# Optimization experiments

Hardware: AMD Instinct MI355X
Metric: run time of the kernel (lower is better)

The kernel has to match this reference:

```python
import math, functools
import jax
import jax.numpy as jnp
from jax import lax
import numpy as np

D_MODEL = 1024
BATCH = 4
SEQ = 8192
DEPTH = 4

CTX_LEN = 256
GRID_W = 64
N_MIXERS = 4
GROUP_W = D_MODEL // N_MIXERS
D_MIX = N_MIXERS * GROUP_W
HEAD_DIM = 64
N_HEADS = GROUP_W // HEAD_DIM
CHUNK = 64
CONV_W = 3
EPS = 1e-6
D_FF = 2816
N_MOD = 9
GLA_RANK = 16
GLA_NORMALISER = 16.0
SSD_STATE = 64
SSD_GROUPS = 2
SSD_CONV_CH = GROUP_W + 2 * SSD_GROUPS * SSD_STATE
S5_CH = 16
S5_GROUPS = GROUP_W // S5_CH
S5_STATE = 64
GLA_COLS = 4 * GROUP_W + 2 * GLA_RANK
SSD_COLS = SSD_CONV_CH + GROUP_W + 2 * N_HEADS
MLSTM_COLS = 4 * GROUP_W + 4 * N_HEADS
S5_COLS = GROUP_W
IN_COLS = GLA_COLS + SSD_COLS + MLSTM_COLS + S5_COLS


def _rmsnorm(t, g):
    tf = t.astype(jnp.float32)
    return (tf * lax.rsqrt(jnp.mean(tf * tf, axis=-1, keepdims=True) + EPS)).astype(t.dtype) * g


def _modnorm(t, m, j, g):
    return _rmsnorm(t, g) * (1.0 + m[:, :, 3 * j + 1]) + m[:, :, 3 * j]


def _gated_add(t, m, j, y, weight):
    return t + (weight * m[:, :, 3 * j + 2] * y).astype(t.dtype)


def _swiglu(h, w_in, w_out):
    gate, up = jnp.split(h @ w_in, 2, axis=-1)
    return (jax.nn.silu(gate) * up) @ w_out


def _split(p, sizes):
    idx = [int(i) for i in np.cumsum(sizes)[:-1]]
    return jnp.split(p, idx, axis=-1)


def _heads(t, n=N_HEADS):
    b, l, _ = t.shape
    return t.reshape(b, l, n, -1).transpose(0, 2, 1, 3)


def _merge(t):
    b, h, l, d = t.shape
    return t.transpose(0, 2, 1, 3).reshape(b, l, h * d)


def _head_rmsnorm(o, g):
    o = o * lax.rsqrt(jnp.mean(o * o, axis=-1, keepdims=True) + EPS)
    return _merge(o) * g


def _dwconv(t, w, bias):
    y = lax.conv_general_dilated(t, w.astype(t.dtype)[:, None, :], window_strides=(1,), padding='SAME',
                                 dimension_numbers=('NWC', 'WIO', 'NWC'), feature_group_count=t.shape[-1])
    return y + bias


def _to_col_major(t, rows):
    b, l, ch = t.shape
    return t.reshape(b, rows, GRID_W, ch).transpose(0, 2, 1, 3).reshape(b, l, ch)


def _to_row_major(t, rows):
    b, l, ch = t.shape
    return t.reshape(b, GRID_W, rows, ch).transpose(0, 2, 1, 3).reshape(b, l, ch)


def _to_chunks(t):
    b, h, l = t.shape[:3]
    return jnp.moveaxis(t.reshape((b, h, l // CHUNK, CHUNK) + t.shape[3:]), 2, 0)


def _from_chunks(t):
    t = jnp.moveaxis(t, 0, 2)
    return t.reshape(t.shape[:2] + (-1,) + t.shape[4:])


def _causal_mask():
    return jnp.tril(jnp.ones((CHUNK, CHUNK), dtype=bool))


def _flip_time(t, reverse):
    return jnp.flip(t, axis=2) if reverse else t


def _bidirectional(runs, ctx_ins, lat_ins):
    out_c, out_l = [], []
    for d in range(2):
        rev = d == 1
        oc, state = runs[d](tuple(_flip_time(t, rev) for t in ctx_ins[d]), None)
        ol, _ = runs[d](tuple(_flip_time(t, rev) for t in lat_ins[d]), state)
        out_c.append(_flip_time(oc, rev))
        out_l.append(_flip_time(ol, rev))
    return out_c[0] + out_c[1], out_l[0] + out_l[1]


def _gla_run(inp, state):
    q, k, v, g = inp
    if state is None:
        state = jnp.zeros(q.shape[:2] + (q.shape[-1], v.shape[-1]), jnp.float32)
    mask = _causal_mask()

    def step(s, blk):
        qc, kc, vc, gc = blk
        b = jnp.cumsum(gc, axis=2)
        q_t = qc * jnp.exp(b)
        att = jnp.where(mask, jnp.einsum('bhtd,bhsd->bhts', q_t, kc * jnp.exp(-b)), 0.0)
        o = jnp.einsum('bhts,bhsv->bhtv', att, vc) + jnp.einsum('bhtd,bhdv->bhtv', q_t, s)
        b_last = b[:, :, -1:, :]
        s = jnp.exp(b_last[:, :, 0])[..., None] * s + jnp.einsum('bhsd,bhsv->bhdv', kc * jnp.exp(b_last - b), vc)
        return s, o

    s, o = lax.scan(step, state, tuple(_to_chunks(t) for t in inp))
    return _from_chunks(o), s


def _gla_mixer(pc, px, w_lr2, b_lr2, g_out):
    def prep(p):
        q, k, v, r, lr_f, lr_b = _split(p, [GROUP_W, GROUP_W, GROUP_W, GROUP_W, GLA_RANK, GLA_RANK])
        q = _heads(q) * HEAD_DIM ** -0.5
        k, v = _heads(k), _heads(v)
        ins = tuple((q, k, v, _heads(jax.nn.log_sigmoid(lr @ w_lr2[d] + b_lr2[d]) / GLA_NORMALISER))
                    for d, lr in enumerate((lr_f, lr_b)))
        return ins, r

    ins_c, r_c = prep(pc)
    ins_x, r_x = prep(px)
    o_c, o_x = _bidirectional((_gla_run, _gla_run), ins_c, ins_x)
    return (_head_rmsnorm(o_c, g_out) * jax.nn.silu(r_c), _head_rmsnorm(o_x, g_out) * jax.nn.silu(r_x))


def _ssd_run(inp, state):
    c_in, b_in, xdt, a = inp
    if state is None:
        state = jnp.zeros(b_in.shape[:2] + (b_in.shape[-1], xdt.shape[-1]), jnp.float32)
    mask = _causal_mask()

    def step(s, blk):
        cc, bc, xc, ac = blk
        cum = jnp.cumsum(ac, axis=-1)
        decay = jnp.exp(jnp.where(mask, cum[..., :, None] - cum[..., None, :], -jnp.inf))
        scores = jnp.einsum('bhtn,bhsn->bhts', cc, bc) * decay
        y = (jnp.einsum('bhts,bhsp->bhtp', scores, xc)
             + jnp.exp(cum)[..., None] * jnp.einsum('bhtn,bhnp->bhtp', cc, s))
        w = jnp.exp(cum[..., -1:] - cum)[..., None]
        s = jnp.exp(cum[..., -1])[..., None, None] * s + jnp.einsum('bhsn,bhsp->bhnp', bc * w, xc)
        return s, y

    s, y = lax.scan(step, state, tuple(_to_chunks(t) for t in inp))
    return _from_chunks(y), s


def _ssd_mixer(pc, px, conv_w, conv_b, a_log, dt_bias, d_skip, g_out):
    hpg = N_HEADS // SSD_GROUPS
    neg_a = -jnp.exp(a_log.astype(jnp.float32))

    def prep(p):
        b, l, _ = p.shape
        xbc, z, dt = _split(p, [SSD_CONV_CH, GROUP_W, 2 * N_HEADS])
        xs, bm, cm = _split(jax.nn.silu(_dwconv(xbc, conv_w, conv_b)),
                            [GROUP_W, SSD_GROUPS * SSD_STATE, SSD_GROUPS * SSD_STATE])
        xs = _heads(xs)
        bm = jnp.repeat(_heads(bm, SSD_GROUPS), hpg, axis=1)
        cm = jnp.repeat(_heads(cm, SSD_GROUPS), hpg, axis=1)
        dt = jax.nn.softplus(dt.reshape(b, l, 2, N_HEADS) + dt_bias).transpose(2, 0, 3, 1)
        ins = tuple((cm, bm, xs * dt[d][..., None], dt[d] * neg_a[d][:, None]) for d in range(2))
        return ins, xs, z

    ins_c, xs_c, z_c = prep(pc)
    ins_x, xs_x, z_x = prep(px)
    o_c, o_x = _bidirectional((_ssd_run, _ssd_run), ins_c, ins_x)

    def out(o, xs, z):
        return _rmsnorm(_merge(o + d_skip[:, None, None] * xs) * jax.nn.silu(z), g_out)

    return out(o_c, xs_c, z_c), out(o_x, xs_x, z_x)


def _mlstm_run(inp, state):
    q, k, v, ig, lf = inp
    if state is None:
        bh = q.shape[:2]
        state = (jnp.zeros(bh + (q.shape[-1], v.shape[-1]), jnp.float32),
                 jnp.zeros(bh + (q.shape[-1],), jnp.float32),
                 jnp.zeros(bh, jnp.float32))
    mask = _causal_mask()

    def step(carry, blk):
        c_s, n_s, m_s = carry
        qc, kc, vc, ic, fc = blk
        f_cum = jnp.cumsum(fc, axis=-1)
        log_intra = jnp.where(mask, f_cum[..., :, None] - f_cum[..., None, :] + ic[..., None, :], -jnp.inf)
        log_inter = f_cum + m_s[..., None]
        m = jnp.maximum(log_inter, jnp.max(log_intra, axis=-1))
        w = jnp.einsum('bhtd,bhsd->bhts', qc, kc) * jnp.exp(log_intra - m[..., None])
        w_inter = jnp.exp(log_inter - m)
        num = jnp.einsum('bhts,bhsv->bhtv', w, vc) + w_inter[..., None] * jnp.einsum('bhtd,bhdv->bhtv', qc, c_s)
        den = jnp.sum(w, axis=-1) + w_inter * jnp.einsum('bhtd,bhd->bht', qc, n_s)
        h = num / jnp.maximum(jnp.abs(den), jnp.exp(-m))[..., None]
        m_new = m[..., -1]
        decay = jnp.exp(f_cum[..., -1] + m_s - m_new)
        k_w = kc * jnp.exp(f_cum[..., -1:] - f_cum + ic - m_new[..., None])[..., None]
        c_s = decay[..., None, None] * c_s + jnp.einsum('bhsd,bhsv->bhdv', k_w, vc)
        n_s = decay[..., None] * n_s + jnp.sum(k_w, axis=2)
        return (c_s, n_s, m_new), h

    final, h = lax.scan(step, state, tuple(_to_chunks(t) for t in inp))
    return _from_chunks(h), final


def _mlstm_mixer(pc, px, conv_w, conv_b, gate_bias, g_out):
    def prep(p):
        b, l, _ = p.shape
        qk, v, o, gates = _split(p, [2 * GROUP_W, GROUP_W, GROUP_W, 4 * N_HEADS])
        q, k = jnp.split(jax.nn.silu(_dwconv(qk, conv_w, conv_b)), 2, axis=-1)
        q, k, v = _heads(q), _heads(k) * HEAD_DIM ** -0.5, _heads(v)
        g = (gates.reshape(b, l, 2, 2, N_HEADS) + gate_bias).transpose(2, 3, 0, 4, 1)
        ins = tuple((q, k, v, g[d, 0], jax.nn.log_sigmoid(g[d, 1])) for d in range(2))
        return ins, o

    ins_c, o_c = prep(pc)
    ins_x, o_x = prep(px)
    h_c, h_x = _bidirectional((_mlstm_run, _mlstm_run), ins_c, ins_x)
    return (_head_rmsnorm(h_c, g_out) * jax.nn.sigmoid(o_c), _head_rmsnorm(h_x, g_out) * jax.nn.sigmoid(o_x))


def _s5_discretise(a_re, a_im, log_step, b_re, b_im):
    a_re = jnp.minimum(a_re.astype(jnp.float32), -1e-4)
    a_im = a_im.astype(jnp.float32)
    b_re, b_im = b_re.astype(jnp.float32), b_im.astype(jnp.float32)
    step = jnp.exp(log_step.astype(jnp.float32))[:, None]
    mag = jnp.exp(a_re * step)
    abar_re, abar_im = mag * jnp.cos(a_im * step), mag * jnp.sin(a_im * step)
    den = a_re * a_re + a_im * a_im
    nr, ni = abar_re - 1.0, abar_im
    coef_re = (nr * a_re + ni * a_im) / den
    coef_im = (ni * a_re - nr * a_im) / den
# ... rest of the reference not shown
```

## Files before the change

### kernel.hip

```cpp
#include <hip/hip_runtime.h>
#include <hip/hip_cooperative_groups.h>
#include <cstdio>
namespace cg = cooperative_groups;

#define LAS __attribute__((address_space(3)))
typedef unsigned short bf16_t;
typedef short bf16x8 __attribute__((ext_vector_type(8)));
typedef float f32x4 __attribute__((ext_vector_type(4)));
typedef unsigned u32x4 __attribute__((ext_vector_type(4)));
typedef unsigned u32x2 __attribute__((ext_vector_type(2)));
typedef LAS unsigned char* lds_t;

constexpr int DM = 1024, NB = 4, SEQ = 8192, DEPTH = 4, CTXL = 256;
constexpr int NLAT = NB * SEQ, NCTX = NB * CTXL, NT = NLAT + NCTX;
constexpr int DFF = 2816, NIN = 3128, NINP = 3328;
constexpr int GLA_Q = 0, GLA_K = 256, GLA_V = 512, GLA_R = 768;
constexpr int SSD_X = 1056, SSD_B = 1312, SSD_C = 1440, SSD_Z = 1568;
constexpr int ML_Q = 1832, ML_V = 2344, ML_O = 2600;
constexpr int S50 = 2872;
constexpr int PGW = 96;
constexpr float EPS = 1e-6f;

constexpr size_t SZ_WFI = (size_t)DEPTH * 2 * 5632 * 1024 * 2;
constexpr size_t SZ_WFO = (size_t)DEPTH * 2 * 1024 * 2816 * 2;
// ... 495 lines not shown
    const int d = tid & 63, o = tid >> 6;
    float wreg[16];
#pragma unroll
    for (int r = 0; r < 16; ++r) wreg[r] = P.in[I_GLAW][(size_t)((l * 2 + dir) * 16 + r) * 256 + h * 64 + d];
    const float bias = P.in[I_GLAB][(l * 2 + dir) * 256 + h * 64 + d];
    for (int i = tid; i < 9216 / 4; i += 512) ((LAS unsigned*)ST)[i] = 0u;
    f32x4 sacc[2] = {(f32x4){0.f, 0.f, 0.f, 0.f}, (f32x4){0.f, 0.f, 0.f, 0.f}};
    const int tm = wid >> 1, tn0 = (wid & 1) * 2;
    __syncthreads();
    u32x4 q8, k8, v8; f32x4 lr4 = (f32x4){0.f, 0.f, 0.f, 0.f};
#define GLA_ISSUE(cc_) do { const int sg_ = (cc_) >= 4, c_ = sg_ ? (cc_) - 4 : (cc_), L_ = sg_ ? SEQ : CTXL; const int t_ = tid >> 3, c8_ = tid & 7; const int lp_ = c_ * 64 + t_, p_ = dir ? (L_ - 1 - lp_) : lp_; \
        const bf16_t* pr_ = PB + (size_t)tok_row(sg_, b, p_, false) * NINP + h * 64 + c8_ * 8; \
        q8 = *(const u32x4*)(pr_ + GLA_Q); k8 = *(const u32x4*)(pr_ + GLA_K); v8 = *(const u32x4*)(pr_ + GLA_V); \
        { const int t2_ = (tid & 255) >> 2, r4_ = tid & 3; const int lp2_ = c_ * 64 + t2_, p2_ = dir ? (L_ - 1 - lp2_) : lp2_; \
            lr4 = *(const f32x4*)(PG + (size_t)tok_row(sg_, b, p2_, false) * PGW + dir * 16 + r4_ * 4); } } while (0)
    GLA_ISSUE(0);
#pragma unroll 1
    for (int cc = 0; cc < 132; ++cc) {
        {
            const int seg = cc >= 4, c = seg ? cc - 4 : cc, L = seg ? SEQ : CTXL;
            asm volatile("s_waitcnt vmcnt(0)" ::: "memory");
            {
                const int t = tid >> 3, c8 = tid & 7;
                *(LAS u32x4*)(QR + t * LDT + c8 * 16) = q8; *(LAS u32x4*)(KR + t * LDT + c8 * 16) = k8;
#pragma unroll
                for (int i = 0; i < 4; ++i) { *(LAS bf16_t*)(VT + (c8 * 8 + 2 * i) * LDT + t * 2) = (bf16_t)(v8[i] & 0xffffu); *(LAS bf16_t*)(VT + (c8 * 8 + 2 * i + 1) * LDT + t * 2) = (bf16_t)(v8[i] >> 16); }
                if (tid < 256) { const int t2 = tid >> 2, r4 = tid & 3; *(LAS f32x4*)(LR + t2 * 16 + r4 * 4) = lr4; }
            }
            __syncthreads();
            if (cc + 1 < 132) GLA_ISSUE(cc + 1);
            float bl[8]; float run = 0.f;
#pragma unroll
            for (int i = 0; i < 8; ++i) {
                const int t = o * 8 + i; float dot = bias;
#pragma unroll
                for (int r4 = 0; r4 < 4; ++r4) { const f32x4 x = *(const LAS f32x4*)(LR + t * 16 + r4 * 4); dot += x[0] * wreg[4 * r4] + x[1] * wreg[4 * r4 + 1] + x[2] * wreg[4 * r4 + 2] + x[3] * wreg[4 * r4 + 3]; }
                run += logsigf_(dot) * (1.0f / 16.0f); bl[i] = run;
            }
            TOT[o * 64 + d] = run;
            __syncthreads();
            {
                float pre = 0.f, tot = 0.f;
#pragma unroll
                for (int o2 = 0; o2 < 8; ++o2) { const float v = TOT[o2 * 64 + d]; if (o2 < o) pre += v; tot += v; }
                float kw[8]; const float et = __expf(tot);
#pragma unroll
                for (int i = 0; i < 8; ++i) {
                    const int t = o * 8 + i; const float bb = pre + bl[i]; const float enb = __expf(-bb);
                    const float qv = bf2f(*(const LAS bf16_t*)(QR + t * LDT + d * 2)), kv = bf2f(*(const LAS bf16_t*)(KR + t * LDT + d * 2));
                    *(LAS bf16_t*)(QT + t * LDT + d * 2) = f2bf(qv * 0.125f * __expf(bb));
                    *(LAS bf16_t*)(KT + t * LDT + d * 2) = f2bf(kv * enb);
                    kw[i] = kv * (et * enb);
                }
                u32x4 w; w.x = cvt_pk_bf16(kw[0], kw[1]); w.y = cvt_pk_bf16(kw[2], kw[3]); w.z = cvt_pk_bf16(kw[4], kw[5]); w.w = cvt_pk_bf16(kw[6], kw[7]);
                *(LAS u32x4*)(KWT + d * LDT + o * 16) = w;
                if (o == 0) DEC[d] = et;
            }
            __syncthreads();
            f32x4 oacc[2];
#pragma unroll
            for (int i = 0; i < 2; ++i) {
                const int tn = tn0 + i; f32x4 a = (f32x4){0.f, 0.f, 0.f, 0.f};
                mma_tile<true, 2, LDT, LDT>(a, QT, tm * 16, KT, tn * 16, fr, fq);
                const int t = tm * 16 + fr, s0 = tn * 16 + fq * 4;
#pragma unroll
                for (int jx = 0; jx < 4; ++jx) a[jx] = (s0 + jx <= t) ? a[jx] : 0.f;
                u32x2 w; w.x = cvt_pk_bf16(a[0], a[1]); w.y = cvt_pk_bf16(a[2], a[3]);
                *(LAS u32x2*)(ATT + t * LDT + s0 * 2) = w;
                oacc[i] = (f32x4){0.f, 0.f, 0.f, 0.f};
                mma_tile<true, 2, LDT, LDT>(oacc[i], QT, tm * 16, ST, tn * 16, fr, fq);
            }
            __syncthreads();
            {
                const int t = tm * 16 + fr; const int lp = c * 64 + t, p = dir ? (L - 1 - lp) : lp;
                bf16_t* orow = OUT + (size_t)tok_row(seg, b, p, false) * 1024 + 0 + h * 64;
#pragma unroll
                for (int i = 0; i < 2; ++i) {
                    const int tn = tn0 + i;
                    mma_tile<true, 2, LDT, LDT>(oacc[i], ATT, tm * 16, VT, tn * 16, fr, fq);
                    u32x2 w; w.x = cvt_pk_bf16(oacc[i][0], oacc[i][1]); w.y = cvt_pk_bf16(oacc[i][2], oacc[i][3]);
                    *(u32x2*)(orow + tn * 16 + fq * 4) = w;
                }
                const f32x4 dv = *(const LAS f32x4*)(DEC + tm * 16 + fq * 4);
#pragma unroll
                for (int i = 0; i < 2; ++i) {
                    const int tn = tn0 + i;
                    sacc[i] *= dv;
                    mma_tile<false, 2, LDT, LDT>(sacc[i], KWT, tm * 16, VT, tn * 16, fr, fq);
                    u32x2 w; w.x = cvt_pk_bf16(sacc[i][0], sacc[i][1]); w.y = cvt_pk_bf16(sacc[i][2], sacc[i][3]);
                    *(LAS u32x2*)(ST + (tn * 16 + fr) * LDT + (tm * 16 + fq * 4) * 2) = w;
                }
            }
            __syncthreads();
        }
    }
}

__device__ __forceinline__ void scan_ssd(CPR P, int l, int b, int h, int dir, lds_t lds) {
    const int tid = opaque_tid(), lane = tid & 63, wid = tid >> 6, fr = lane & 15, fq = lane >> 4;
    const bf16_t* PB = (const bf16_t*)(P.ws + WS_PB); const float* PG = (const float*)(P.ws + WS_PG);
    bf16_t* OUT = (bf16_t*)(P.ws + (dir ? WS_H2 : WS_H));
    lds_t CM = lds, BM = lds + 9216, XT = lds + 18432, BWT = lds + 27648, SC = lds + 36864, ST = lds + 46080, XS = lds + 55296, RAW = lds + 64512;
    LAS float* CUM = (LAS float*)(lds + 90912); LAS float* DTV = (LAS float*)(lds + 91168); LAS float* EWV = (LAS float*)(lds + 91424);
    constexpr int RS = 400;
    const int d = tid & 63, o = tid >> 6, g2 = h >> 1;
    const float* cw = P.in[I_SSDCW] + (size_t)l * 3 * 512; const float* cb = P.in[I_SSDCB] + (size_t)l * 512;
    const int chv[3] = {h * 64 + d, 256 + g2 * 64 + d, 384 + g2 * 64 + d};
    float w0[3], w1[3], w2[3], wb[3];
#pragma unroll
    for (int g = 0; g < 3; ++g) { w0[g] = cw[(dir ? 2 : 0) * 512 + chv[g]]; w1[g] = cw[512 + chv[g]]; w2[g] = cw[(dir ? 0 : 2) * 512 + chv[g]]; wb[g] = cb[chv[g]]; }
    const float dtb = P.in[I_SSDDTB][(l * 2 + dir) * 4 + h], nega = -__expf(P.in[I_SSDALOG][(l * 2 + dir) * 4 + h]), dsk = P.in[I_SSDD][l * 4 + h]; const float dskv = dir == 0 ? dsk : 0.f;
    for (int i = tid; i < 9216 / 4; i += 512) ((LAS unsigned*)ST)[i] = 0u;
    f32x4 sacc[2] = {(f32x4){0.f, 0.f, 0.f, 0.f}, (f32x4){0.f, 0.f, 0.f, 0.f}};
    const int tm = wid >> 1, tn0 = (wid & 1) * 2;
    __syncthreads();
    u32x4 rw[4]; float dtraw = 0.f;
#define SSD_LD(dst_, lp_) do { int lpp_ = (lp_); lpp_ = lpp_ < 0 ? 0 : (lpp_ >= L_ ? L_ - 1 : lpp_); const int p_ = dir ? (L_ - 1 - lpp_) : lpp_; \
        const int col_ = cgp_ == 0 ? SSD_X + h * 64 : (cgp_ == 1 ? SSD_B + g2 * 64 : SSD_C + g2 * 64); dst_ = *(const u32x4*)(PB + (size_t)tok_row(sg_, b, p_, true) * NINP + col_ + c8_ * 8); } while (0)
#define SSD_ISSUE(cc_) do { const int sg_ = (cc_) >= 4, c_ = sg_ ? (cc_) - 4 : (cc_), L_ = sg_ ? SEQ : CTXL; \
        _Pragma("unroll") for (int k_ = 0; k_ < 3; ++k_) { const int idx_ = tid + 512 * k_; const int rr_ = idx_ / 24, rem_ = idx_ % 24, cgp_ = rem_ >> 3, c8_ = rem_ & 7; SSD_LD(rw[k_], c_ * 64 + rr_); } \
        { const int th_ = tid % 48; const int rr_ = th_ / 24, rem_ = th_ % 24, cgp_ = rem_ >> 3, c8_ = rem_ & 7; SSD_LD(rw[3], c_ * 64 + (rr_ ? 64 : -1)); } \
        { const int lp_ = c_ * 64 + lane, p_ = dir ? (L_ - 1 - lp_) : lp_; dtraw = PG[(size_t)tok_row(sg_, b, p_, true) * PGW + 32 + dir * 4 + h]; } } while (0)
    SSD_ISSUE(0);
#pragma unroll 1
    for (int cc = 0; cc < 132; ++cc) {
        {
            const int seg = cc >= 4, c = seg ? cc - 4 : cc, L = seg ? SEQ : CTXL;
            asm volatile("s_waitcnt vmcnt(0)" ::: "memory");
            {
#pragma unroll
                for (int k = 0; k < 3; ++k) { const int idx = tid + 512 * k; const int rr = idx / 24, rem = idx % 24, cgp = rem >> 3, c8 = rem & 7; *(LAS u32x4*)(RAW + (rr + 1) * RS + cgp * 128 + c8 * 16) = rw[k]; }
                if (tid < 48) { const int rr = tid / 24, rem = tid % 24, cgp = rem >> 3, c8 = rem & 7; const int lph = c * 64 + (rr ? 64 : -1);
                    *(LAS u32x4*)(RAW + (rr ? 65 : 0) * RS + cgp * 128 + c8 * 16) = (lph >= 0 && lph < L) ? rw[3] : (u32x4){0u, 0u, 0u, 0u}; }
            }
            if (wid == 0) { const float dt = softplusf_(dtraw + dtb);
                const float cum = wave_scan_add(dt * nega, lane); DTV[lane] = dt; CUM[lane] = cum;
                const float clv = __int_as_float(__builtin_amdgcn_readlane(__float_as_int(cum), 63)); EWV[lane] = __expf(clv - cum); }
            __syncthreads();
            if (cc + 1 < 132) SSD_ISSUE(cc + 1);
            {
                const float cl = CUM[63];
                float xt[8], bw[8];
#pragma unroll
                for (int g = 0; g < 3; ++g) {
                    float prev = bf2f(*(const LAS bf16_t*)(RAW + (o * 8 + 0) * RS + g * 128 + d * 2)), cur = bf2f(*(const LAS bf16_t*)(RAW + (o * 8 + 1) * RS + g * 128 + d * 2));
#pragma unroll
                    for (int i = 0; i < 8; ++i) {
                        const int t = o * 8 + i; const float nxt = bf2f(*(const LAS bf16_t*)(RAW + (t + 2) * RS + g * 128 + d * 2)); const float dtv_ = DTV[t], ewv_ = EWV[t];
                        const float v = siluf_(w0[g] * prev + w1[g] * cur + w2[g] * nxt + wb[g]); prev = cur; cur = nxt;
                        if (g == 0) { *(LAS bf16_t*)(XS + t * LDT + d * 2) = f2bf(v); xt[i] = v * dtv_; }
                        else if (g == 1) { *(LAS bf16_t*)(BM + t * LDT + d * 2) = f2bf(v); bw[i] = v * ewv_; }
                        else { *(LAS bf16_t*)(CM + t * LDT + d * 2) = f2bf(v); }
                    }
                }
                u32x4 w; w.x = cvt_pk_bf16(xt[0], xt[1]); w.y = cvt_pk_bf16(xt[2], xt[3]); w.z = cvt_pk_bf16(xt[4], xt[5]); w.w = cvt_pk_bf16(xt[6], xt[7]);
                *(LAS u32x4*)(XT + d * LDT + o * 16) = w;
                w.x = cvt_pk_bf16(bw[0], bw[1]); w.y = cvt_pk_bf16(bw[2], bw[3]); w.z = cvt_pk_bf16(bw[4], bw[5]); w.w = cvt_pk_bf16(bw[6], bw[7]);
                *(LAS u32x4*)(BWT + d * LDT + o * 16) = w;
            }
            __syncthreads();
            f32x4 yacc[2];
            {
                const int t = tm * 16 + fr; const float ct = CUM[t]; const float ect = __expf(ct);
#pragma unroll
                for (int i = 0; i < 2; ++i) {
                    const int tn = tn0 + i; f32x4 a = (f32x4){0.f, 0.f, 0.f, 0.f};
                    mma_tile<true, 2, LDT, LDT>(a, CM, tm * 16, BM, tn * 16, fr, fq);
                    const int s0 = tn * 16 + fq * 4; const f32x4 cs = *(const LAS f32x4*)(CUM + s0);
#pragma unroll
                    for (int jx = 0; jx < 4; ++jx) a[jx] = (s0 + jx <= t) ? a[jx] * __expf(ct - cs[jx]) : 0.f;
                    u32x2 w; w.x = cvt_pk_bf16(a[0], a[1]); w.y = cvt_pk_bf16(a[2], a[3]);
                    *(LAS u32x2*)(SC + t * LDT + s0 * 2) = w;
                    yacc[i] = (f32x4){0.f, 0.f, 0.f, 0.f};
                    mma_tile<true, 2, LDT, LDT>(yacc[i], CM, tm * 16, ST, tn * 16, fr, fq);
                    yacc[i] *= ect;
                }
            }
            __syncthreads();
            {
                const int t = tm * 16 + fr; const int lp = c * 64 + t, p = dir ? (L - 1 - lp) : lp;
                bf16_t* orow = OUT + (size_t)tok_row(seg, b, p, true) * 1024 + 256 + h * 64;
#pragma unroll
                for (int i = 0; i < 2; ++i) {
                    const int tn = tn0 + i, p0 = tn * 16 + fq * 4;
                    mma_tile<true, 2, LDT, LDT>(yacc[i], SC, tm * 16, XT, tn * 16, fr, fq);
                    {
                        const u32x2 xs = *(const LAS u32x2*)(XS + t * LDT + p0 * 2);
                        yacc[i][0] += dskv * bflo(xs.x); yacc[i][1] += dskv * bfhi(xs.x); yacc[i][2] += dskv * bflo(xs.y); yacc[i][3] += dskv * bfhi(xs.y); }
                    u32x2 w; w.x = cvt_pk_bf16(yacc[i][0], yacc[i][1]); w.y = cvt_pk_bf16(yacc[i][2], yacc[i][3]);
                    *(u32x2*)(orow + p0) = w;
                }
                const float ecl_in = CUM[63]; const float ecl = __expf(ecl_in);
#pragma unroll
                for (int i = 0; i < 2; ++i) {
                    const int tn = tn0 + i;
                    sacc[i] *= ecl;
                    mma_tile<false, 2, LDT, LDT>(sacc[i], BWT, tm * 16, XT, tn * 16, fr, fq);
                    u32x2 w; w.x = cvt_pk_bf16(sacc[i][0], sacc[i][1]); w.y = cvt_pk_bf16(sacc[i][2], sacc[i][3]);
                    *(LAS u32x2*)(ST + (tn * 16 + fr) * LDT + (tm * 16 + fq * 4) * 2) = w;
                }
            }
            __syncthreads();
        }
    }
}

__device__ __forceinline__ void scan_mlstm(CPR P, int l, int b, int h, int dir, lds_t lds) {
    const int tid = opaque_tid(), lane = tid & 63, wid = tid >> 6, fr = lane & 15, fq = lane >> 4;
    const bf16_t* PB = (const bf16_t*)(P.ws + WS_PB); const float* PG = (const float*)(P.ws + WS_PG);
    bf16_t* OUT = (bf16_t*)(P.ws + (dir ? WS_H2 : WS_H));
    lds_t QM = lds, KM = lds + 9216, KWT = lds + 18432, WM = lds + 27648, VT = lds + 36864, CT = lds + 48384, RAW = lds + 59904;
    LAS float* FV = (LAS float*)(lds + 77856); LAS float* AV = (LAS float*)(lds + 78112); LAS float* MV = (LAS float*)(lds + 78368); LAS float* DEN = (LAS float*)(lds + 78624); LAS float* KWE = (LAS float*)(lds + 79648);
    constexpr int RS = 272;
    const int d = tid & 63, o = tid >> 6;
    const float* cw = P.in[I_MLCW] + (size_t)l * 3 * 512; const float* cb = P.in[I_MLCB] + (size_t)l * 512;
    const int chv[2] = {h * 64 + d, 256 + h * 64 + d};
    float w0[2], w1[2], w2[2], wb[2];
#pragma unroll
    for (int g = 0; g < 2; ++g) { w0[g] = cw[(dir ? 2 : 0) * 512 + chv[g]]; w1[g] = cw[512 + chv[g]]; w2[g] = cw[(dir ? 0 : 2) * 512 + chv[g]]; wb[g] = cb[chv[g]]; }
    const float gbi = P.in[I_MLGB][l * 16 + dir * 8 + h], gbf = P.in[I_MLGB][l * 16 + dir * 8 + 4 + h];
    for (int i = tid; i < 11520 / 4; i += 512) ((LAS unsigned*)CT)[i] = 0u;
    for (int i = tid; i < 16 * LDT / 4; i += 512) ((LAS unsigned*)(VT + 64 * LDT))[i] = (i < LDT / 4) ? 0x3F803F80u : 0u;
    f32x4 cacc[3] = {(f32x4){0.f, 0.f, 0.f, 0.f}, (f32x4){0.f, 0.f, 0.f, 0.f}, (f32x4){0.f, 0.f, 0.f, 0.f}};
    float m_s = 0.f;
    const int tm = wid >> 1, tn0 = (wid & 1) * 2; const bool extra = (wid & 1) == 0;
    __syncthreads();
    u32x4 rw[3], v8; float graw_i = 0.f, graw_f = 0.f;
#define ML_LD(dst_, lp_) do { int lpp_ = (lp_); lpp_ = lpp_ < 0 ? 0 : (lpp_ >= L_ ? L_ - 1 : lpp_); const int p_ = dir ? (L_ - 1 - lpp_) : lpp_; \
        dst_ = *(const u32x4*)(PB + (size_t)tok_row(sg_, b, p_, false) * NINP + ML_Q + cgp_ * 256 + h * 64 + c8_ * 8); } while (0)
#define ML_ISSUE(cc_) do { const int sg_ = (cc_) >= 4, c_ = sg_ ? (cc_) - 4 : (cc_), L_ = sg_ ? SEQ : CTXL; \
        _Pragma("unroll") for (int k_ = 0; k_ < 2; ++k_) { const int idx_ = tid + 512 * k_; const int rr_ = idx_ >> 4, rem_ = idx_ & 15, cgp_ = rem_ >> 3, c8_ = rem_ & 7; ML_LD(rw[k_], c_ * 64 + rr_); } \
        { const int th_ = tid & 31; const int rr_ = th_ >> 4, rem_ = th_ & 15, cgp_ = rem_ >> 3, c8_ = rem_ & 7; ML_LD(rw[2], c_ * 64 + (rr_ ? 64 : -1)); } \
        { const int t_ = tid >> 3, c8_ = tid & 7; const int lp_ = c_ * 64 + t_, p_ = dir ? (L_ - 1 - lp_) : lp_; v8 = *(const u32x4*)(PB + (size_t)tok_row(sg_, b, p_, false) * NINP + ML_V + h * 64 + c8_ * 8); } \
        { const int lp_ = c_ * 64 + lane, p_ = dir ? (L_ - 1 - lp_) : lp_; const float* pg_ = PG + (size_t)tok_row(sg_, b, p_, false) * PGW + 64 + dir * 8 + h; graw_i = pg_[0]; graw_f = pg_[4]; } } while (0)
    ML_ISSUE(0);
#pragma unroll 1
    for (int cc = 0; cc < 132; ++cc) {
        {
            const int seg = cc >= 4, c = seg ? cc - 4 : cc, L = seg ? SEQ : CTXL;
            asm volatile("s_waitcnt vmcnt(0)" ::: "memory");
            {
#pragma unroll
                for (int k = 0; k < 2; ++k) { const int idx = tid + 512 * k; const int rr = idx >> 4, rem = idx & 15, cgp = rem >> 3, c8 = rem & 7; *(LAS u32x4*)(RAW + (rr + 1) * RS + cgp * 128 + c8 * 16) = rw[k]; }
                if (tid < 32) { const int rr = tid >> 4, rem = tid & 15, cgp = rem >> 3, c8 = rem & 7; const int lph = c * 64 + (rr ? 64 : -1);
                    *(LAS u32x4*)(RAW + (rr ? 65 : 0) * RS + cgp * 128 + c8 * 16) = (lph >= 0 && lph < L) ? rw[2] : (u32x4){0u, 0u, 0u, 0u}; }
                const int t = tid >> 3, c8 = tid & 7;
#pragma unroll
                for (int i = 0; i < 4; ++i) { *(LAS bf16_t*)(VT + (c8 * 8 + 2 * i) * LDT + t * 2) = (bf16_t)(v8[i] & 0xffffu); *(LAS bf16_t*)(VT + (c8 * 8 + 2 * i + 1) * LDT + t * 2) = (bf16_t)(v8[i] >> 16); }
            }
            if (wid == 0) {
                const float ig = graw_i + gbi, lf = logsigf_(graw_f + gbf);
                const float F = wave_scan_add(lf, lane); const float a = ig - F; const float M = fmaxf(wave_scan_max(a, lane), m_s);
                FV[lane] = F; AV[lane] = a; MV[lane] = M;
                const float m63 = __int_as_float(__builtin_amdgcn_readlane(__float_as_int(M), 63)); KWE[lane] = __expf(a - m63); }
            __syncthreads();
            if (cc + 1 < 132) ML_ISSUE(cc + 1);
            {
                const float M63 = MV[63];
                float kw[8];
#pragma unroll
                for (int g = 0; g < 2; ++g) {
                    float prev = bf2f(*(const LAS bf16_t*)(RAW + (o * 8 + 0) * RS + g * 128 + d * 2)), cur = bf2f(*(const LAS bf16_t*)(RAW + (o * 8 + 1) * RS + g * 128 + d * 2));
#pragma unroll
                    for (int i = 0; i < 8; ++i) {
                        const int t = o * 8 + i; const float nxt = bf2f(*(const LAS bf16_t*)(RAW + (t + 2) * RS + g * 128 + d * 2));
                        const float v = siluf_(w0[g] * prev + w1[g] * cur + w2[g] * nxt + wb[g]); prev = cur; cur = nxt;
                        if (g == 0) { *(LAS bf16_t*)(QM + t * LDT + d * 2) = f2bf(v); }
                        else { const float kk = v * 0.125f; *(LAS bf16_t*)(KM + t * LDT + d * 2) = f2bf(kk); kw[i] = kk * KWE[t]; }
                    }
                }
                u32x4 w; w.x = cvt_pk_bf16(kw[0], kw[1]); w.y = cvt_pk_bf16(kw[2], kw[3]); w.z = cvt_pk_bf16(kw[4], kw[5]); w.w = cvt_pk_bf16(kw[6], kw[7]);
                *(LAS u32x4*)(KWT + d * LDT + o * 16) = w;
            }
            __syncthreads();
            f32x4 hacc[3];
            const int trow = tm * 16 + fr; const float Mt = MV[trow];
            {
                const float winter = __expf(m_s - Mt);
#pragma unroll
                for (int i = 0; i < 2; ++i) {
                    const int tn = tn0 + i; f32x4 a = (f32x4){0.f, 0.f, 0.f, 0.f};
                    mma_tile<true, 2, LDT, LDT>(a, QM, tm * 16, KM, tn * 16, fr, fq);
                    const int s0 = tn * 16 + fq * 4; const f32x4 as = *(const LAS f32x4*)(AV + s0);
#pragma unroll
                    for (int jx = 0; jx < 4; ++jx) a[jx] = (s0 + jx <= trow) ? a[jx] * __expf(as[jx] - Mt) : 0.f;
                    u32x2 w; w.x = cvt_pk_bf16(a[0], a[1]); w.y = cvt_pk_bf16(a[2], a[3]);
                    *(LAS u32x2*)(WM + trow * LDT + s0 * 2) = w;
                    hacc[i] = (f32x4){0.f, 0.f, 0.f, 0.f};
                    mma_tile<true, 2, LDT, LDT>(hacc[i], QM, tm * 16, CT, tn * 16, fr, fq);
                    hacc[i] *= winter;
                }
                hacc[2] = (f32x4){0.f, 0.f, 0.f, 0.f};
                if (extra) { mma_tile<true, 2, LDT, LDT>(hacc[2], QM, tm * 16, CT, 64, fr, fq); hacc[2] *= winter; }
            }
            __syncthreads();
#pragma unroll
            for (int i = 0; i < 2; ++i) mma_tile<true, 2, LDT, LDT>(hacc[i], WM, tm * 16, VT, (tn0 + i) * 16, fr, fq);
            if (extra) { mma_tile<true, 2, LDT, LDT>(hacc[2], WM, tm * 16, VT, 64, fr, fq); DEN[fq * 64 + trow] = hacc[2][0]; }
            __syncthreads();
            {
                const int lp = c * 64 + trow, p = dir ? (L - 1 - lp) : lp;
                bf16_t* orow = OUT + (size_t)tok_row(seg, b, p, false) * 1024 + 512 + h * 64;
                const float den = DEN[trow], mt = FV[trow] + Mt; const float inv = 1.0f / fmaxf(fabsf(den), __expf(-mt));
#pragma unroll
                for (int i = 0; i < 2; ++i) {
                    u32x2 w; w.x = cvt_pk_bf16(hacc[i][0] * inv, hacc[i][1] * inv); w.y = cvt_pk_bf16(hacc[i][2] * inv, hacc[i][3] * inv);
                    *(u32x2*)(orow + (tn0 + i) * 16 + fq * 4) = w;
                }
                const float M63 = MV[63]; const float decay = __expf(m_s - M63);
#pragma unroll
                for (int i = 0; i < 2; ++i) {
                    const int tn = tn0 + i;
                    cacc[i] *= decay;
                    mma_tile<false, 2, LDT, LDT>(cacc[i], KWT, tm * 16, VT, tn * 16, fr, fq);
                    u32x2 w; w.x = cvt_pk_bf16(cacc[i][0], cacc[i][1]); w.y = cvt_pk_bf16(cacc[i][2], cacc[i][3]);
                    *(LAS u32x2*)(CT + (tn * 16 + fr) * LDT + (tm * 16 + fq * 4) * 2) = w;
                }
                if (extra) {
                    cacc[2] *= decay;
                    mma_tile<false, 2, LDT, LDT>(cacc[2], KWT, tm * 16, VT, 64, fr, fq);
                    u32x2 w; w.x = cvt_pk_bf16(cacc[2][0], cacc[2][1]); w.y = cvt_pk_bf16(cacc[2][2], cacc[2][3]);
                    *(LAS u32x2*)(CT + (64 + fr) * LDT + (tm * 16 + fq * 4) * 2) = w;
                }
                m_s = FV[63] + M63;
            }
            __syncthreads();
        }
    }
}

__device__ __forceinline__ void scan_s5(CPR P, int l, int b, int g, int dir, lds_t lds) {
    const int tid = opaque_tid(), lane = tid & 63, wid = tid >> 6, fr = lane & 15, fq = lane >> 4;
    const bf16_t* PB = (const bf16_t*)(P.ws + WS_PB);
    bf16_t* OUT = (bf16_t*)(P.ws + (dir ? WS_H2 : WS_H));
    constexpr int US = 80, HS = 272;
    lds_t UA = lds, BB = lds + 5120, HB = lds + 49152, CB = lds + 66560;
    LAS float* BU = (LAS float*)(lds + 15360); LAS float* EO = (LAS float*)(lds + 70912);
    const int n = tid & 63, o = tid >> 6;
    const int pidx = ((l * 2 + dir) * 16 + g) * 64 + n;
    const float are = fminf(P.in[I_S5ARE][pidx], -1e-4f), aim = P.in[I_S5AIM][pidx], step = expf(P.in[I_S5LS][(l * 2 + dir) * 16 + g]);
// ... 281 lines not shown
```

Before: 9.631 ms.

## Double-buffer chunk staging in GLA, SSD and mLSTM scans

The GLA, SSD and mLSTM scan loops now keep two ping-pong copies of their per-chunk LDS staging buffers: the raw/transposed inputs and the gate prefix-scan vectors. The next chunk is written into the idle buffer at the end of each iteration, and the global load for the chunk after that is issued right away. This removes one block-wide barrier per chunk and lets the global load latency overlap with the current chunk's compute. The cost is a much larger LDS footprint, which can lower occupancy, plus slightly more address arithmetic. The global prefetch is also now two chunks ahead.

```diff
diff --git a/kernel.hip b/kernel.hip
--- a/kernel.hip
+++ b/kernel.hip
@@ -533,27 +533,28 @@
         q8 = *(const u32x4*)(pr_ + GLA_Q); k8 = *(const u32x4*)(pr_ + GLA_K); v8 = *(const u32x4*)(pr_ + GLA_V); \
         { const int t2_ = (tid & 255) >> 2, r4_ = tid & 3; const int lp2_ = c_ * 64 + t2_, p2_ = dir ? (L_ - 1 - lp2_) : lp2_; \
             lr4 = *(const f32x4*)(PG + (size_t)tok_row(sg_, b, p2_, false) * PGW + dir * 16 + r4_ * 4); } } while (0)
+    constexpr int D_GA = 80384, D_LR = 108032 - 73728;
+#define GLA_STAGE(pp_) do { lds_t QRp_ = QR + (pp_) * D_GA; lds_t KRp_ = KR + (pp_) * D_GA; lds_t VTp_ = VT + (pp_) * D_GA; LAS float* LRp_ = LR + (pp_) * (D_LR / 4); \
+        asm volatile("s_waitcnt vmcnt(0)" ::: "memory"); \
+        { const int t_ = tid >> 3, c8_ = tid & 7; \
+          *(LAS u32x4*)(QRp_ + t_ * LDT + c8_ * 16) = q8; *(LAS u32x4*)(KRp_ + t_ * LDT + c8_ * 16) = k8; \
+          _Pragma("unroll") for (int i_ = 0; i_ < 4; ++i_) { *(LAS bf16_t*)(VTp_ + (c8_ * 8 + 2 * i_) * LDT + t_ * 2) = (bf16_t)(v8[i_] & 0xffffu); *(LAS bf16_t*)(VTp_ + (c8_ * 8 + 2 * i_ + 1) * LDT + t_ * 2) = (bf16_t)(v8[i_] >> 16); } \
+          if (tid < 256) { const int t2_ = tid >> 2, r4_ = tid & 3; *(LAS f32x4*)(LRp_ + t2_ * 16 + r4_ * 4) = lr4; } } } while (0)
     GLA_ISSUE(0);
+    GLA_STAGE(0);
+    GLA_ISSUE(1);
+    __syncthreads();
 #pragma unroll 1
     for (int cc = 0; cc < 132; ++cc) {
         {
-            const int seg = cc >= 4, c = seg ? cc - 4 : cc, L = seg ? SEQ : CTXL;
-            asm volatile("s_waitcnt vmcnt(0)" ::: "memory");
-            {
-                const int t = tid >> 3, c8 = tid & 7;
-                *(LAS u32x4*)(QR + t * LDT + c8 * 16) = q8; *(LAS u32x4*)(KR + t * LDT + c8 * 16) = k8;
-#pragma unroll
-                for (int i = 0; i < 4; ++i) { *(LAS bf16_t*)(VT + (c8 * 8 + 2 * i) * LDT + t * 2) = (bf16_t)(v8[i] & 0xffffu); *(LAS bf16_t*)(VT + (c8 * 8 + 2 * i + 1) * LDT + t * 2) = (bf16_t)(v8[i] >> 16); }
-                if (tid < 256) { const int t2 = tid >> 2, r4 = tid & 3; *(LAS f32x4*)(LR + t2 * 16 + r4 * 4) = lr4; }
-            }
-            __syncthreads();
-            if (cc + 1 < 132) GLA_ISSUE(cc + 1);
+            const int seg = cc >= 4, c = seg ? cc - 4 : cc, L = seg ? SEQ : CTXL; const int pb = cc & 1;
+            lds_t QRc = QR + pb * D_GA; lds_t KRc = KR + pb * D_GA; lds_t VTc = VT + pb * D_GA; LAS float* LRc = LR + pb * (D_LR / 4);
             float bl[8]; float run = 0.f;
 #pragma unroll
             for (int i = 0; i < 8; ++i) {
                 const int t = o * 8 + i; float dot = bias;
 #pragma unroll
-                for (int r4 = 0; r4 < 4; ++r4) { const f32x4 x = *(const LAS f32x4*)(LR + t * 16 + r4 * 4); dot += x[0] * wreg[4 * r4] + x[1] * wreg[4 * r4 + 1] + x[2] * wreg[4 * r4 + 2] + x[3] * wreg[4 * r4 + 3]; }
+                for (int r4 = 0; r4 < 4; ++r4) { const f32x4 x = *(const LAS f32x4*)(LRc + t * 16 + r4 * 4); dot += x[0] * wreg[4 * r4] + x[1] * wreg[4 * r4 + 1] + x[2] * wreg[4 * r4 + 2] + x[3] * wreg[4 * r4 + 3]; }
                 run += logsigf_(dot) * (1.0f / 16.0f); bl[i] = run;
             }
             TOT[o * 64 + d] = run;
@@ -566,7 +567,7 @@
 #pragma unroll
                 for (int i = 0; i < 8; ++i) {
                     const int t = o * 8 + i; const float bb = pre + bl[i]; const float enb = __expf(-bb);
-                    const float qv = bf2f(*(const LAS bf16_t*)(QR + t * LDT + d * 2)), kv = bf2f(*(const LAS bf16_t*)(KR + t * LDT + d * 2));
+                    const float qv = bf2f(*(const LAS bf16_t*)(QRc + t * LDT + d * 2)), kv = bf2f(*(const LAS bf16_t*)(KRc + t * LDT + d * 2));
                     *(LAS bf16_t*)(QT + t * LDT + d * 2) = f2bf(qv * 0.125f * __expf(bb));
                     *(LAS bf16_t*)(KT + t * LDT + d * 2) = f2bf(kv * enb);
                     kw[i] = kv * (et * enb);
@@ -596,7 +597,7 @@
 #pragma unroll
                 for (int i = 0; i < 2; ++i) {
                     const int tn = tn0 + i;
-                    mma_tile<true, 2, LDT, LDT>(oacc[i], ATT, tm * 16, VT, tn * 16, fr, fq);
+                    mma_tile<true, 2, LDT, LDT>(oacc[i], ATT, tm * 16, VTc, tn * 16, fr, fq);
                     u32x2 w; w.x = cvt_pk_bf16(oacc[i][0], oacc[i][1]); w.y = cvt_pk_bf16(oacc[i][2], oacc[i][3]);
                     *(u32x2*)(orow + tn * 16 + fq * 4) = w;
                 }
@@ -605,11 +606,12 @@
                 for (int i = 0; i < 2; ++i) {
                     const int tn = tn0 + i;
                     sacc[i] *= dv;
-                    mma_tile<false, 2, LDT, LDT>(sacc[i], KWT, tm * 16, VT, tn * 16, fr, fq);
+                    mma_tile<false, 2, LDT, LDT>(sacc[i], KWT, tm * 16, VTc, tn * 16, fr, fq);
                     u32x2 w; w.x = cvt_pk_bf16(sacc[i][0], sacc[i][1]); w.y = cvt_pk_bf16(sacc[i][2], sacc[i][3]);
                     *(LAS u32x2*)(ST + (tn * 16 + fr) * LDT + (tm * 16 + fq * 4) * 2) = w;
                 }
             }
+            if (cc + 1 < 132) { GLA_STAGE(pb ^ 1); if (cc + 2 < 132) GLA_ISSUE(cc + 2); }
             __syncthreads();
         }
     }
@@ -640,32 +642,32 @@
         _Pragma("unroll") for (int k_ = 0; k_ < 3; ++k_) { const int idx_ = tid + 512 * k_; const int rr_ = idx_ / 24, rem_ = idx_ % 24, cgp_ = rem_ >> 3, c8_ = rem_ & 7; SSD_LD(rw[k_], c_ * 64 + rr_); } \
         { const int th_ = tid % 48; const int rr_ = th_ / 24, rem_ = th_ % 24, cgp_ = rem_ >> 3, c8_ = rem_ & 7; SSD_LD(rw[3], c_ * 64 + (rr_ ? 64 : -1)); } \
         { const int lp_ = c_ * 64 + lane, p_ = dir ? (L_ - 1 - lp_) : lp_; dtraw = PG[(size_t)tok_row(sg_, b, p_, true) * PGW + 32 + dir * 4 + h]; } } while (0)
+    constexpr int D_SB = 91904 - 64512;
+#define SSD_STAGE(cn_, pp_) do { const int sgS_ = (cn_) >= 4, cS_ = sgS_ ? (cn_) - 4 : (cn_), LS_ = sgS_ ? SEQ : CTXL; \
+        lds_t RAWp_ = RAW + (pp_) * D_SB; LAS float* CUMp_ = CUM + (pp_) * (D_SB / 4); LAS float* DTVp_ = DTV + (pp_) * (D_SB / 4); LAS float* EWVp_ = EWV + (pp_) * (D_SB / 4); \
+        asm volatile("s_waitcnt vmcnt(0)" ::: "memory"); \
+        _Pragma("unroll") for (int k_ = 0; k_ < 3; ++k_) { const int idx_ = tid + 512 * k_; const int rr_ = idx_ / 24, rem_ = idx_ % 24, cgp_ = rem_ >> 3, c8_ = rem_ & 7; *(LAS u32x4*)(RAWp_ + (rr_ + 1) * RS + cgp_ * 128 + c8_ * 16) = rw[k_]; } \
+        if (tid < 48) { const int rr_ = tid / 24, rem_ = tid % 24, cgp_ = rem_ >> 3, c8_ = rem_ & 7; const int lph_ = cS_ * 64 + (rr_ ? 64 : -1); \
+            *(LAS u32x4*)(RAWp_ + (rr_ ? 65 : 0) * RS + cgp_ * 128 + c8_ * 16) = (lph_ >= 0 && lph_ < LS_) ? rw[3] : (u32x4){0u, 0u, 0u, 0u}; } \
+        if (wid == 0) { const float dt_ = softplusf_(dtraw + dtb); const float cum_ = wave_scan_add(dt_ * nega, lane); DTVp_[lane] = dt_; CUMp_[lane] = cum_; \
+            const float clv_ = __int_as_float(__builtin_amdgcn_readlane(__float_as_int(cum_), 63)); EWVp_[lane] = __expf(clv_ - cum_); } } while (0)
     SSD_ISSUE(0);
+    SSD_STAGE(0, 0);
+    SSD_ISSUE(1);
+    __syncthreads();
 #pragma unroll 1
     for (int cc = 0; cc < 132; ++cc) {
         {
-            const int seg = cc >= 4, c = seg ? cc - 4 : cc, L = seg ? SEQ : CTXL;
-            asm volatile("s_waitcnt vmcnt(0)" ::: "memory");
+            const int seg = cc >= 4, c = seg ? cc - 4 : cc, L = seg ? SEQ : CTXL; const int pb = cc & 1;
+            lds_t RAWc = RAW + pb * D_SB; LAS float* CUMc = CUM + pb * (D_SB / 4); LAS float* DTVc = DTV + pb * (D_SB / 4); LAS float* EWVc = EWV + pb * (D_SB / 4);
             {
-#pragma unroll
-                for (int k = 0; k < 3; ++k) { const int idx = tid + 512 * k; const int rr = idx / 24, rem = idx % 24, cgp = rem >> 3, c8 = rem & 7; *(LAS u32x4*)(RAW + (rr + 1) * RS + cgp * 128 + c8 * 16) = rw[k]; }
-                if (tid < 48) { const int rr = tid / 24, rem = tid % 24, cgp = rem >> 3, c8 = rem & 7; const int lph = c * 64 + (rr ? 64 : -1);
-                    *(LAS u32x4*)(RAW + (rr ? 65 : 0) * RS + cgp * 128 + c8 * 16) = (lph >= 0 && lph < L) ? rw[3] : (u32x4){0u, 0u, 0u, 0u}; }
-            }
-            if (wid == 0) { const float dt = softplusf_(dtraw + dtb);
-                const float cum = wave_scan_add(dt * nega, lane); DTV[lane] = dt; CUM[lane] = cum;
-                const float clv = __int_as_float(__builtin_amdgcn_readlane(__float_as_int(cum), 63)); EWV[lane] = __expf(clv - cum); }
-            __syncthreads();
-            if (cc + 1 < 132) SSD_ISSUE(cc + 1);
-            {
-                const float cl = CUM[63];
                 float xt[8], bw[8];
 #pragma unroll
                 for (int g = 0; g < 3; ++g) {
-                    float prev = bf2f(*(const LAS bf16_t*)(RAW + (o * 8 + 0) * RS + g * 128 + d * 2)), cur = bf2f(*(const LAS bf16_t*)(RAW + (o * 8 + 1) * RS + g * 128 + d * 2));
+                    float prev = bf2f(*(const LAS bf16_t*)(RAWc + (o * 8 + 0) * RS + g * 128 + d * 2)), cur = bf2f(*(const LAS bf16_t*)(RAWc + (o * 8 + 1) * RS + g * 128 + d * 2));
 #pragma unroll
                     for (int i = 0; i < 8; ++i) {
-                        const int t = o * 8 + i; const float nxt = bf2f(*(const LAS bf16_t*)(RAW + (t + 2) * RS + g * 128 + d * 2)); const float dtv_ = DTV[t], ewv_ = EWV[t];
+                        const int t = o * 8 + i; const float nxt = bf2f(*(const LAS bf16_t*)(RAWc + (t + 2) * RS + g * 128 + d * 2)); const float dtv_ = DTVc[t], ewv_ = EWVc[t];
                         const float v = siluf_(w0[g] * prev + w1[g] * cur + w2[g] * nxt + wb[g]); prev = cur; cur = nxt;
                         if (g == 0) { *(LAS bf16_t*)(XS + t * LDT + d * 2) = f2bf(v); xt[i] = v * dtv_; }
                         else if (g == 1) { *(LAS bf16_t*)(BM + t * LDT + d * 2) = f2bf(v); bw[i] = v * ewv_; }
@@ -680,12 +682,12 @@
             __syncthreads();
             f32x4 yacc[2];
             {
-                const int t = tm * 16 + fr; const float ct = CUM[t]; const float ect = __expf(ct);
+                const int t = tm * 16 + fr; const float ct = CUMc[t]; const float ect = __expf(ct);
 #pragma unroll
                 for (int i = 0; i < 2; ++i) {
                     const int tn = tn0 + i; f32x4 a = (f32x4){0.f, 0.f, 0.f, 0.f};
                     mma_tile<true, 2, LDT, LDT>(a, CM, tm * 16, BM, tn * 16, fr, fq);
-                    const int s0 = tn * 16 + fq * 4; const f32x4 cs = *(const LAS f32x4*)(CUM + s0);
+                    const int s0 = tn * 16 + fq * 4; const f32x4 cs = *(const LAS f32x4*)(CUMc + s0);
 #pragma unroll
                     for (int jx = 0; jx < 4; ++jx) a[jx] = (s0 + jx <= t) ? a[jx] * __expf(ct - cs[jx]) : 0.f;
                     u32x2 w; w.x = cvt_pk_bf16(a[0], a[1]); w.y = cvt_pk_bf16(a[2], a[3]);
@@ -709,7 +711,7 @@
                     u32x2 w; w.x = cvt_pk_bf16(yacc[i][0], yacc[i][1]); w.y = cvt_pk_bf16(yacc[i][2], yacc[i][3]);
                     *(u32x2*)(orow + p0) = w;
                 }
-                const float ecl_in = CUM[63]; const float ecl = __expf(ecl_in);
+                const float ecl_in = CUMc[63]; const float ecl = __expf(ecl_in);
 #pragma unroll
                 for (int i = 0; i < 2; ++i) {
                     const int tn = tn0 + i;
@@ -719,6 +721,7 @@
                     *(LAS u32x2*)(ST + (tn * 16 + fr) * LDT + (tm * 16 + fq * 4) * 2) = w;
                 }
             }
+            if (cc + 1 < 132) { SSD_STAGE(cc + 1, pb ^ 1); if (cc + 2 < 132) SSD_ISSUE(cc + 2); }
             __syncthreads();
         }
     }
@@ -739,7 +742,8 @@
     for (int g = 0; g < 2; ++g) { w0[g] = cw[(dir ? 2 : 0) * 512 + chv[g]]; w1[g] = cw[512 + chv[g]]; w2[g] = cw[(dir ? 0 : 2) * 512 + chv[g]]; wb[g] = cb[chv[g]]; }
     const float gbi = P.in[I_MLGB][l * 16 + dir * 8 + h], gbf = P.in[I_MLGB][l * 16 + dir * 8 + 4 + h];
     for (int i = tid; i < 11520 / 4; i += 512) ((LAS unsigned*)CT)[i] = 0u;
-    for (int i = tid; i < 16 * LDT / 4; i += 512) ((LAS unsigned*)(VT + 64 * LDT))[i] = (i < LDT / 4) ? 0x3F803F80u : 0u;
+    constexpr int D_VT = 80000 - 36864, D_RAW = 91520 - 59904, D_G = 31744;
+    for (int i = tid; i < 16 * LDT / 4; i += 512) { const unsigned v = (i < LDT / 4) ? 0x3F803F80u : 0u; ((LAS unsigned*)(VT + 64 * LDT))[i] = v; ((LAS unsigned*)(VT + D_VT + 64 * LDT))[i] = v; }
     f32x4 cacc[3] = {(f32x4){0.f, 0.f, 0.f, 0.f}, (f32x4){0.f, 0.f, 0.f, 0.f}, (f32x4){0.f, 0.f, 0.f, 0.f}};
     float m_s = 0.f;
     const int tm = wid >> 1, tn0 = (wid & 1) * 2; const bool extra = (wid & 1) == 0;
@@ -752,40 +756,38 @@
         { const int th_ = tid & 31; const int rr_ = th_ >> 4, rem_ = th_ & 15, cgp_ = rem_ >> 3, c8_ = rem_ & 7; ML_LD(rw[2], c_ * 64 + (rr_ ? 64 : -1)); } \
         { const int t_ = tid >> 3, c8_ = tid & 7; const int lp_ = c_ * 64 + t_, p_ = dir ? (L_ - 1 - lp_) : lp_; v8 = *(const u32x4*)(PB + (size_t)tok_row(sg_, b, p_, false) * NINP + ML_V + h * 64 + c8_ * 8); } \
         { const int lp_ = c_ * 64 + lane, p_ = dir ? (L_ - 1 - lp_) : lp_; const float* pg_ = PG + (size_t)tok_row(sg_, b, p_, false) * PGW + 64 + dir * 8 + h; graw_i = pg_[0]; graw_f = pg_[4]; } } while (0)
+#define ML_STAGE(cn_, pp_) do { const int sgS_ = (cn_) >= 4, cS_ = sgS_ ? (cn_) - 4 : (cn_), LS_ = sgS_ ? SEQ : CTXL; \
+        lds_t RAWp_ = RAW + (pp_) * D_RAW; lds_t VTp_ = VT + (pp_) * D_VT; LAS float* FVp_ = FV + (pp_) * (D_G / 4); LAS float* AVp_ = AV + (pp_) * (D_G / 4); LAS float* MVp_ = MV + (pp_) * (D_G / 4); LAS float* KWEp_ = KWE + (pp_) * (D_G / 4); \
+        asm volatile("s_waitcnt vmcnt(0)" ::: "memory"); \
+        _Pragma("unroll") for (int k_ = 0; k_ < 2; ++k_) { const int idx_ = tid + 512 * k_; const int rr_ = idx_ >> 4, rem_ = idx_ & 15, cgp_ = rem_ >> 3, c8_ = rem_ & 7; *(LAS u32x4*)(RAWp_ + (rr_ + 1) * RS + cgp_ * 128 + c8_ * 16) = rw[k_]; } \
+        if (tid < 32) { const int rr_ = tid >> 4, rem_ = tid & 15, cgp_ = rem_ >> 3, c8_ = rem_ & 7; const int lph_ = cS_ * 64 + (rr_ ? 64 : -1); \
+            *(LAS u32x4*)(RAWp_ + (rr_ ? 65 : 0) * RS + cgp_ * 128 + c8_ * 16) = (lph_ >= 0 && lph_ < LS_) ? rw[2] : (u32x4){0u, 0u, 0u, 0u}; } \
+        { const int t_ = tid >> 3, c8_ = tid & 7; \
+          _Pragma("unroll") for (int i_ = 0; i_ < 4; ++i_) { *(LAS bf16_t*)(VTp_ + (c8_ * 8 + 2 * i_) * LDT + t_ * 2) = (bf16_t)(v8[i_] & 0xffffu); *(LAS bf16_t*)(VTp_ + (c8_ * 8 + 2 * i_ + 1) * LDT + t_ * 2) = (bf16_t)(v8[i_] >> 16); } } \
+        if (wid == 0) { const float ig_ = graw_i + gbi, lf_ = logsigf_(graw_f + gbf); \
+            const float F_ = wave_scan_add(lf_, lane); const float a_ = ig_ - F_; const float M_ = fmaxf(wave_scan_max(a_, lane), m_s); \
+            FVp_[lane] = F_; AVp_[lane] = a_; MVp_[lane] = M_; \
+            const float m63_ = __int_as_float(__builtin_amdgcn_readlane(__float_as_int(M_), 63)); KWEp_[lane] = __expf(a_ - m63_); } } while (0)
     ML_ISSUE(0);
+    ML_STAGE(0, 0);
+    ML_ISSUE(1);
+    __syncthreads();
 #pragma unroll 1
     for (int cc = 0; cc < 132; ++cc) {
         {
-            const int seg = cc >= 4, c = seg ? cc - 4 : cc, L = seg ? SEQ : CTXL;
-            asm volatile("s_waitcnt vmcnt(0)" ::: "memory");
+            const int seg = cc >= 4, c = seg ? cc - 4 : cc, L = seg ? SEQ : CTXL; const int pb = cc & 1;
+            lds_t RAWc = RAW + pb * D_RAW; lds_t VTc = VT + pb * D_VT; LAS float* FVc = FV + pb * (D_G / 4); LAS float* AVc = AV + pb * (D_G / 4); LAS float* MVc = MV + pb * (D_G / 4); LAS float* KWEc = KWE + pb * (D_G / 4);
             {
-#pragma unroll
-                for (int k = 0; k < 2; ++k) { const int idx = tid + 512 * k; const int rr = idx >> 4, rem = idx & 15, cgp = rem >> 3, c8 = rem & 7; *(LAS u32x4*)(RAW + (rr + 1) * RS + cgp * 128 + c8 * 16) = rw[k]; }
-                if (tid < 32) { const int rr = tid >> 4, rem = tid & 15, cgp = rem >> 3, c8 = rem & 7; const int lph = c * 64 + (rr ? 64 : -1);
-                    *(LAS u32x4*)(RAW + (rr ? 65 : 0) * RS + cgp * 128 + c8 * 16) = (lph >= 0 && lph < L) ? rw[2] : (u32x4){0u, 0u, 0u, 0u}; }
-                const int t = tid >> 3, c8 = tid & 7;
-#pragma unroll
-                for (int i = 0; i < 4; ++i) { *(LAS bf16_t*)(VT + (c8 * 8 + 2 * i) * LDT + t * 2) = (bf16_t)(v8[i] & 0xffffu); *(LAS bf16_t*)(VT + (c8 * 8 + 2 * i + 1) * LDT + t * 2) = (bf16_t)(v8[i] >> 16); }
-            }
-            if (wid == 0) {
-                const float ig = graw_i + gbi, lf = logsigf_(graw_f + gbf);
-                const float F = wave_scan_add(lf, lane); const float a = ig - F; const float M = fmaxf(wave_scan_max(a, lane), m_s);
-                FV[lane] = F; AV[lane] = a; MV[lane] = M;
-                const float m63 = __int_as_float(__builtin_amdgcn_readlane(__float_as_int(M), 63)); KWE[lane] = __expf(a - m63); }
-            __syncthreads();
-            if (cc + 1 < 132) ML_ISSUE(cc + 1);
-            {
-                const float M63 = MV[63];
                 float kw[8];
 #pragma unroll
                 for (int g = 0; g < 2; ++g) {
-                    float prev = bf2f(*(const LAS bf16_t*)(RAW + (o * 8 + 0) * RS + g * 128 + d * 2)), cur = bf2f(*(const LAS bf16_t*)(RAW + (o * 8 + 1) * RS + g * 128 + d * 2));
+                    float prev = bf2f(*(const LAS bf16_t*)(RAWc + (o * 8 + 0) * RS + g * 128 + d * 2)), cur = bf2f(*(const LAS bf16_t*)(RAWc + (o * 8 + 1) * RS + g * 128 + d * 2));
 #pragma unroll
                     for (int i = 0; i < 8; ++i) {
-                        const int t = o * 8 + i; const float nxt = bf2f(*(const LAS bf16_t*)(RAW + (t + 2) * RS + g * 128 + d * 2));
+                        const int t = o * 8 + i; const float nxt = bf2f(*(const LAS bf16_t*)(RAWc + (t + 2) * RS + g * 128 + d * 2));
                         const float v = siluf_(w0[g] * prev + w1[g] * cur + w2[g] * nxt + wb[g]); prev = cur; cur = nxt;
                         if (g == 0) { *(LAS bf16_t*)(QM + t * LDT + d * 2) = f2bf(v); }
-                        else { const float kk = v * 0.125f; *(LAS bf16_t*)(KM + t * LDT + d * 2) = f2bf(kk); kw[i] = kk * KWE[t]; }
+                        else { const float kk = v * 0.125f; *(LAS bf16_t*)(KM + t * LDT + d * 2) = f2bf(kk); kw[i] = kk * KWEc[t]; }
                     }
                 }
                 u32x4 w; w.x = cvt_pk_bf16(kw[0], kw[1]); w.y = cvt_pk_bf16(kw[2], kw[3]); w.z = cvt_pk_bf16(kw[4], kw[5]); w.w = cvt_pk_bf16(kw[6], kw[7]);
@@ -793,14 +795,14 @@
             }
             __syncthreads();
             f32x4 hacc[3];
-            const int trow = tm * 16 + fr; const float Mt = MV[trow];
+            const int trow = tm * 16 + fr; const float Mt = MVc[trow];
             {
                 const float winter = __expf(m_s - Mt);
 #pragma unroll
                 for (int i = 0; i < 2; ++i) {
                     const int tn = tn0 + i; f32x4 a = (f32x4){0.f, 0.f, 0.f, 0.f};
                     mma_tile<true, 2, LDT, LDT>(a, QM, tm * 16, KM, tn * 16, fr, fq);
-                    const int s0 = tn * 16 + fq * 4; const f32x4 as = *(const LAS f32x4*)(AV + s0);
+                    const int s0 = tn * 16 + fq * 4; const f32x4 as = *(const LAS f32x4*)(AVc + s0);
 #pragma unroll
                     for (int jx = 0; jx < 4; ++jx) a[jx] = (s0 + jx <= trow) ? a[jx] * __expf(as[jx] - Mt) : 0.f;
                     u32x2 w; w.x = cvt_pk_bf16(a[0], a[1]); w.y = cvt_pk_bf16(a[2], a[3]);
@@ -814,35 +816,36 @@
             }
             __syncthreads();
 #pragma unroll
-            for (int i = 0; i < 2; ++i) mma_tile<true, 2, LDT, LDT>(hacc[i], WM, tm * 16, VT, (tn0 + i) * 16, fr, fq);
-            if (extra) { mma_tile<true, 2, LDT, LDT>(hacc[2], WM, tm * 16, VT, 64, fr, fq); DEN[fq * 64 + trow] = hacc[2][0]; }
+            for (int i = 0; i < 2; ++i) mma_tile<true, 2, LDT, LDT>(hacc[i], WM, tm * 16, VTc, (tn0 + i) * 16, fr, fq);
+            if (extra) { mma_tile<true, 2, LDT, LDT>(hacc[2], WM, tm * 16, VTc, 64, fr, fq); DEN[fq * 64 + trow] = hacc[2][0]; }
             __syncthreads();
             {
                 const int lp = c * 64 + trow, p = dir ? (L - 1 - lp) : lp;
                 bf16_t* orow = OUT + (size_t)tok_row(seg, b, p, false) * 1024 + 512 + h * 64;
-                const float den = DEN[trow], mt = FV[trow] + Mt; const float inv = 1.0f / fmaxf(fabsf(den), __expf(-mt));
+                const float den = DEN[trow], mt = FVc[trow] + Mt; const float inv = 1.0f / fmaxf(fabsf(den), __expf(-mt));
 #pragma unroll
                 for (int i = 0; i < 2; ++i) {
                     u32x2 w; w.x = cvt_pk_bf16(hacc[i][0] * inv, hacc[i][1] * inv); w.y = cvt_pk_bf16(hacc[i][2] * inv, hacc[i][3] * inv);
                     *(u32x2*)(orow + (tn0 + i) * 16 + fq * 4) = w;
                 }
-                const float M63 = MV[63]; const float decay = __expf(m_s - M63);
+                const float M63 = MVc[63]; const float decay = __expf(m_s - M63);
 #pragma unroll
                 for (int i = 0; i < 2; ++i) {
                     const int tn = tn0 + i;
                     cacc[i] *= decay;
-                    mma_tile<false, 2, LDT, LDT>(cacc[i], KWT, tm * 16, VT, tn * 16, fr, fq);
+                    mma_tile<false, 2, LDT, LDT>(cacc[i], KWT, tm * 16, VTc, tn * 16, fr, fq);
                     u32x2 w; w.x = cvt_pk_bf16(cacc[i][0], cacc[i][1]); w.y = cvt_pk_bf16(cacc[i][2], cacc[i][3]);
                     *(LAS u32x2*)(CT + (tn * 16 + fr) * LDT + (tm * 16 + fq * 4) * 2) = w;
                 }
                 if (extra) {
                     cacc[2] *= decay;
-                    mma_tile<false, 2, LDT, LDT>(cacc[2], KWT, tm * 16, VT, 64, fr, fq);
+                    mma_tile<false, 2, LDT, LDT>(cacc[2], KWT, tm * 16, VTc, 64, fr, fq);
                     u32x2 w; w.x = cvt_pk_bf16(cacc[2][0], cacc[2][1]); w.y = cvt_pk_bf16(cacc[2][2], cacc[2][3]);
                     *(LAS u32x2*)(CT + (64 + fr) * LDT + (tm * 16 + fq * 4) * 2) = w;
                 }
-                m_s = FV[63] + M63;
-            }
+                m_s = FVc[63] + M63;
+            }
+            if (cc + 1 < 132) { ML_STAGE(cc + 1, pb ^ 1); if (cc + 2 < 132) ML_ISSUE(cc + 2); }
             __syncthreads();
         }
     }
```

Result: no change. 9.587 ms (-0.5%).
